# Performance work log

Measured on AMD Instinct MI355X. Metric: run time of the kernel, lower is better.

The kernel has to match this reference:

```python
"""Hybrid parallel-head-group backbone for a diffusion / flow-matching generator.

Each of DEPTH layers: adaLN-modulated RMSNorm -> one combined input projection whose
columns are partitioned among three token mixers running side by side on the same
normalised input (differential attention | chunked spatial-gating MLP | multi-scale
pooling), outputs concatenated over head groups -> one output projection -> gated residual;
then adaLN-modulated RMSNorm -> squared-ReLU MLP -> gated residual. Context tokens form an
un-noised prefix sharing all layer weights, modulated by c_ctx, reading only context.

Inputs: x (BATCH, SEQ, D_MODEL), c (BATCH, D_MODEL), ctx (BATCH, CTX_LEN, D_MODEL),
c_ctx (D_MODEL,), per-layer parameters stacked on a leading DEPTH axis.
Output: latent stream (BATCH, SEQ, D_MODEL).
"""
import math
import jax, jax.numpy as jnp
from jax import lax
import numpy as np


D_MODEL = 1024
BATCH = 8
SEQ = 4096
DEPTH = 4

CTX_LEN = 256
GRID_W = 64
EPS = 1e-6

DA_HEADS = 4
DA_WIDTH = D_MODEL // 2
DA_HEAD_DIM = DA_WIDTH // (2 * DA_HEADS)
ROPE_BASE = 10000.0
Q_BLOCK = 128

CM_GROUPS = 4
CM_WIDTH = D_MODEL // 4
CM_GROUP_DIM = CM_WIDTH // CM_GROUPS
CHUNK = 128

POOL_WINDOWS = (2, 4, 8, 16)
PL_WIDTH = D_MODEL // 4
PL_GROUP_DIM = PL_WIDTH // len(POOL_WINDOWS)

MIX_WIDTH = DA_WIDTH + CM_WIDTH + PL_WIDTH
IN_WIDTH = 3 * DA_WIDTH + 2 * CM_WIDTH + PL_WIDTH
D_FF = 4 * D_MODEL


def rmsnorm(x, g):
    xf = x.astype(jnp.float32)
    y = xf * lax.rsqrt(jnp.mean(xf * xf, axis=-1, keepdims=True) + EPS)
    return (y * g.astype(jnp.float32)).astype(x.dtype)


def modulation(cond, w_ada, b_ada):
    m = jax.nn.silu(cond) @ w_ada + b_ada
    return jnp.split(m, 6, axis=-1)


def modulate(h, shift, scale):
    return h * (1 + scale) + shift


def axial_rope_tables(n_tokens):
    n_rows = n_tokens // GRID_W
    row = jnp.repeat(jnp.arange(n_rows), GRID_W).astype(jnp.float32)
    col = jnp.tile(jnp.arange(GRID_W), n_rows).astype(jnp.float32)
    n_freq = DA_HEAD_DIM // 4
    inv = ROPE_BASE ** (-jnp.arange(n_freq, dtype=jnp.float32) / n_freq)
    ang = jnp.stack([row[:, None] * inv, col[:, None] * inv], axis=1)
    return jnp.cos(ang), jnp.sin(ang)


def apply_axial_rope(x, cos, sin):
    n_freq = x.shape[-1] // 4
    xs = x.astype(jnp.float32).reshape(x.shape[:-1] + (2, 2, n_freq))
    x1 = xs[..., 0, :]
    x2 = xs[..., 1, :]
    c = cos[None, :, None, None]
    s = sin[None, :, None, None]
    out = jnp.stack([x1 * c - x2 * s, x2 * c + x1 * s], axis=-2)
    return out.reshape(x.shape).astype(x.dtype)


def diff_attention(q, k, v, lam):
    scale = DA_HEAD_DIM ** -0.5
    s = jnp.einsum('bqhjd,bkhjd->bhjqk', q, k).astype(jnp.float32) * scale
    p = jax.nn.softmax(s, axis=-1)
    a = p[:, :, 0] - lam * p[:, :, 1]
    return jnp.einsum('bhqk,bkhe->bqhe', a.astype(v.dtype), v)


def latent_diff_attention(ql, kl, vl, kc, vc, lam):
    b, t, h, _, d = ql.shape
    k = jnp.concatenate([kc, kl], axis=1)
    v = jnp.concatenate([vc, vl], axis=1)
    nb = t // Q_BLOCK
    qb = jnp.moveaxis(ql.reshape(b, nb, Q_BLOCK, h, 2, d), 1, 0)
    out = lax.map(lambda qblk: diff_attention(qblk, k, v, lam), qb)
    return jnp.moveaxis(out, 0, 1).reshape(b, t, h, 2 * d)


def chunk_spatial_gating(u, v, g_v, w_s, b_s):
    b, t, _ = v.shape
    n = t // CHUNK
    vn = rmsnorm(v.reshape(b, t, CM_GROUPS, CM_GROUP_DIM), g_v.reshape(CM_GROUPS, CM_GROUP_DIM))
    vn = vn.reshape(b, n, CHUNK, CM_GROUPS, CM_GROUP_DIM)
    vm = jnp.einsum('gpq,bnqgc->bnpgc', w_s, vn) + b_s.T[:, :, None]
    return u * vm.reshape(b, t, CM_WIDTH)


def multiscale_pool(x, w_pool, s_pool):
    b, t, _ = x.shape
    xg = x.reshape(b, t, len(POOL_WINDOWS), PL_GROUP_DIM)
    pos = jnp.arange(t)
    outs = []
    for gi, w in enumerate(POOL_WINDOWS):
        xs = xg[:, :, gi].astype(jnp.float32)
        cs = jnp.concatenate([jnp.zeros_like(xs[:, :1]), jnp.cumsum(xs, axis=1)], axis=1)
        lo = jnp.clip(pos - w // 2, 0, t)
        hi = jnp.clip(pos + (w - w // 2), 0, t)
        mean = (cs[:, hi] - cs[:, lo]) / (hi - lo).astype(jnp.float32)[None, :, None]
        outs.append(mean - xs)
    d = jnp.stack(outs, axis=2).astype(x.dtype)
    y = jnp.einsum('btgc,gce->btge', d, w_pool).reshape(b, t, PL_WIDTH)
    return y * s_pool


def split_projection(h, w_in):
    z = h @ w_in
    b, t, _ = z.shape
    cuts = np.cumsum([DA_WIDTH, DA_WIDTH, DA_WIDTH, CM_WIDTH, CM_WIDTH])
    q, k, v, u, gv, p = jnp.split(z, [int(i) for i in cuts], axis=-1)
    q = q.reshape(b, t, DA_HEADS, 2, DA_HEAD_DIM)
    k = k.reshape(b, t, DA_HEADS, 2, DA_HEAD_DIM)
    v = v.reshape(b, t, DA_HEADS, 2 * DA_HEAD_DIM)
    return q, k, v, u, gv, p


def merge_heads(a, g_sub, lam_init, u, gv, p, g_v, w_s, b_s, w_pool, s_pool, w_out):
    b, t = a.shape[:2]
    a = (rmsnorm(a, g_sub) * (1 - lam_init)).reshape(b, t, DA_WIDTH)
    m_b = chunk_spatial_gating(u, gv, g_v, w_s, b_s)
    m_c = multiscale_pool(p, w_pool, s_pool)
    return jnp.concatenate([a, m_b, m_c], axis=-1) @ w_out


def sq_relu_mlp(h, w1, w2):
    return jnp.square(jax.nn.relu(h @ w1)) @ w2


def setup_inputs(seed: int = 0) -> dict:
    key = jax.random.key(seed)
    ks = jax.random.split(key, 24)
    f32 = jnp.float32
    nrm = lambda k, shape: jax.random.normal(k, shape, f32)
    L = DEPTH
    return {
        'x': nrm(ks[0], (BATCH, SEQ, D_MODEL)),
        'c': nrm(ks[1], (BATCH, D_MODEL)),
        'ctx': nrm(ks[2], (BATCH, CTX_LEN, D_MODEL)),
        'c_ctx': nrm(ks[3], (D_MODEL,)),
        'w_ada': nrm(ks[4], (L, D_MODEL, 6 * D_MODEL)) * (0.5 * D_MODEL ** -0.5),
        'b_ada': nrm(ks[5], (L, 6 * D_MODEL)) * 0.02,
        'g_norm_mix': 1.0 + 0.02 * nrm(ks[6], (L, D_MODEL)),
        'g_norm_mlp': 1.0 + 0.02 * nrm(ks[7], (L, D_MODEL)),
        'w_in': nrm(ks[8], (L, D_MODEL, IN_WIDTH)) * D_MODEL ** -0.5,
        'lam_q1': 0.1 * nrm(ks[9], (L, DA_HEAD_DIM)),
        'lam_k1': 0.1 * nrm(ks[10], (L, DA_HEAD_DIM)),
        'lam_q2': 0.1 * nrm(ks[11], (L, DA_HEAD_DIM)),
        'lam_k2': 0.1 * nrm(ks[12], (L, DA_HEAD_DIM)),
        'g_subln': 1.0 + 0.02 * nrm(ks[13], (L, 2 * DA_HEAD_DIM)),
        'g_vnorm': 1.0 + 0.02 * nrm(ks[14], (L, CM_WIDTH)),
        'w_spatial': nrm(ks[15], (L, CM_GROUPS, CHUNK, CHUNK)) * CHUNK ** -0.5,
        'b_spatial': 1.0 + 0.02 * nrm(ks[16], (L, CM_GROUPS, CHUNK)),
        'w_pool': nrm(ks[17], (L, len(POOL_WINDOWS), PL_GROUP_DIM, PL_GROUP_DIM)) * PL_GROUP_DIM ** -0.5,
        's_pool': 1.0 + 0.02 * nrm(ks[18], (L, PL_WIDTH)),
        'w_out': nrm(ks[19], (L, MIX_WIDTH, D_MODEL)) * MIX_WIDTH ** -0.5,
        'w1': nrm(ks[20], (L, D_MODEL, D_FF)) * D_MODEL ** -0.5,
        'w2': nrm(ks[21], (L, D_FF, D_MODEL)) * D_FF ** -0.5,
        'g_final': 1.0 + 0.02 * nrm(ks[22], (D_MODEL,)),
    }


def reference(x, c, ctx, c_ctx, w_ada, b_ada, g_norm_mix, g_norm_mlp, w_in,
              lam_q1, lam_k1, lam_q2, lam_k2, g_subln, g_vnorm, w_spatial, b_spatial,
              w_pool, s_pool, w_out, w1, w2, g_final):
    xl = x
    xc = ctx
    cos, sin = axial_rope_tables(xl.shape[1])
    for l in range(DEPTH):
        last = l == DEPTH - 1
        lam_init = 0.8 - 0.6 * math.exp(-0.3 * l)
        lam = (jnp.exp(jnp.sum(lam_q1[l].astype(jnp.float32) * lam_k1[l].astype(jnp.float32)))
               - jnp.exp(jnp.sum(lam_q2[l].astype(jnp.float32) * lam_k2[l].astype(jnp.float32)))
               + lam_init)
        sh1, sc1, gt1, sh2, sc2, gt2 = [m[:, None, :] for m in modulation(c, w_ada[l], b_ada[l])]
        csh1, csc1, cgt1, csh2, csc2, cgt2 = modulation(c_ctx, w_ada[l], b_ada[l])

        hl = modulate(rmsnorm(xl, g_norm_mix[l]), sh1, sc1)
        hc = modulate(rmsnorm(xc, g_norm_mix[l]), csh1, csc1)
        ql, kl, vl, ul, gvl, pl = split_projection(hl, w_in[l])
        qc, kc, vc, uc, gvc, pc = split_projection(hc, w_in[l])
        ql = apply_axial_rope(ql, cos, sin)
        kl = apply_axial_rope(kl, cos, sin)
        al = latent_diff_attention(ql, kl, vl, kc, vc, lam)
        mix_l = merge_heads(al, g_subln[l], lam_init, ul, gvl, pl, g_vnorm[l], w_spatial[l],
                            b_spatial[l], w_pool[l], s_pool[l], w_out[l])
        xl = xl + gt1 * mix_l
        if not last:
            ac = diff_attention(qc, kc, vc, lam)
            mix_c = merge_heads(ac, g_subln[l], lam_init, uc, gvc, pc, g_vnorm[l], w_spatial[l],
                                b_spatial[l], w_pool[l], s_pool[l], w_out[l])
            xc = xc + cgt1 * mix_c

        hl = modulate(rmsnorm(xl, g_norm_mlp[l]), sh2, sc2)
        xl = xl + gt2 * sq_relu_mlp(hl, w1[l], w2[l])
        if not last:
            hc = modulate(rmsnorm(xc, g_norm_mlp[l]), csh2, csc2)
            xc = xc + cgt2 * sq_relu_mlp(hc, w1[l], w2[l])
    return rmsnorm(xl, g_final)
```

## Files before the change

### kernel.hip

```cpp
#include <hip/hip_runtime.h>
#include <hip/hip_cooperative_groups.h>
#include <cstdio>
#include <cstdint>
namespace cg = cooperative_groups;
__device__ __forceinline__ int opaque_tid() { int t = threadIdx.x; asm volatile("" : "+v"(t)); return t; }
namespace pg8 {
#define PG8_LAS __attribute__((address_space(3)))
typedef unsigned short bf16_t;
typedef short bf16x8 __attribute__((ext_vector_type(8)));
typedef float f32x4 __attribute__((ext_vector_type(4)));
typedef unsigned u32x4 __attribute__((ext_vector_type(4)));
constexpr int BM = 256, BK = 64, HALF = 128, HTB = HALF * BK * 2  , STAGE_BYTES = 8 * HTB, NXCD = 8, WGM = 8;

__host__ __device__ __forceinline__ int lds_byte(int r, int c) { const int st = (r >> 4) * 2 + (c >> 5), rr = r & 15, cc = c & 31, ob = rr * 64 + cc * 2; return st * 1024 + (ob ^ (((ob >> 9) & 1) << 5)); }
__host__ __device__ __forceinline__ void stage_rc(int b, int& R, int& C) { const int st = b / 1024, sb = b % 1024, swz = sb ^ (((sb >> 9) & 1) << 5); R = (st >> 1) * 16 + swz / 64; C = (st & 1) * 32 + (swz % 64) / 2; }
__host__ __device__ __forceinline__ int perm32(int rho) { const int n = rho >> 4, i = rho & 15; return 8 * (i >> 2) + 4 * n + (i & 3); }

struct Unit { int pm, pn; };
struct Gemm { const bf16_t* A; const bf16_t* Bt; int M, N, K, ld; };

struct StaticOrder {
    int nM, nN, nwg, G, c;
    __host__ __device__ void init(int M, int N, int G_, int c_) { nM = M / BM; nN = N / BM; nwg = nM * nN; G = G_; c = c_; }
    __host__ __device__ bool next(int i, Unit& u) const {
// ... 258 lines not shown
struct EpiSqRelu {
    static constexpr bool PERM = true, AFTER_DRAIN = false;
    bf16* O; int ldc; const float* ssq; const float* bias;
    __device__ __forceinline__ void operator()(const pg8::f32x4 (&acc)[2][2][4][2], const pg8::Unit& u, int wr, int wc, int fr, int fq) const {
        const int row0 = u.pm * 256 + wr * 64 + fr, col0 = u.pn * 256 + wc * 32 + 8 * fq;
        const float* bp = bias + (size_t)((u.pm < ML / 256) ? (u.pm >> 4) : 8) * DFF + col0;
        f32x4 bv[2][2];
#pragma unroll
        for (int bj = 0; bj < 2; ++bj)
#pragma unroll
            for (int n = 0; n < 2; ++n) bv[bj][n] = *(const f32x4*)(bp + bj * 128 + n * 4);
#pragma unroll
        for (int ai = 0; ai < 2; ++ai)
#pragma unroll
            for (int m = 0; m < 4; ++m) { const int row = row0 + ai * 128 + m * 16; bf16* rowp = O + (size_t)row * ldc + col0;
                float rstd;
                { const f32x4* sp = (const f32x4*)(ssq + (size_t)row * 16); const f32x4 a = sp[0] + sp[1] + sp[2] + sp[3]; rstd = rsqrtf(((a[0] + a[1]) + (a[2] + a[3])) * (1.f / DM) + EPS); }
#pragma unroll
                for (int bj = 0; bj < 2; ++bj) {
                    f32x4 v0 = acc[ai][bj][m][0] * rstd + bv[bj][0], v1 = acc[ai][bj][m][1] * rstd + bv[bj][1];
#pragma unroll
                    for (int e = 0; e < 4; ++e) { const float a = fmaxf(v0[e], 0.f), b = fmaxf(v1[e], 0.f); v0[e] = a * a; v1[e] = b * b; }
                    u32x4 w; w.x = cvtpk(v0[0], v0[1]); w.y = cvtpk(v0[2], v0[3]); w.z = cvtpk(v1[0], v1[1]); w.w = cvtpk(v1[2], v1[3]);
                    *(u32x4*)(rowp + bj * 128) = w; } }
    }
};
#ifndef EPIRES_FENCE
#define EPIRES_FENCE
#endif
struct EpiRes {
    static constexpr bool PERM = true, AFTER_DRAIN = false;
    const void* srcL; _Float16* dstL; const void* srcC; _Float16* dstC; int src_f32; const float* gate;
    const float* nxt_g; const float* nxt_sc; bf16* XG; float* ssq;
    __device__ __forceinline__ void operator()(const pg8::f32x4 (&acc)[2][2][4][2], const pg8::Unit& u, int wr, int wc, int fr, int fq) const {
        const bool lat = u.pm < ML / 256;
        const int bidx = lat ? (u.pm >> 4) : 8;
        const float* g = gate + (size_t)bidx * 6144;
        const size_t rbase = lat ? 0 : (size_t)ML * DM;
        const float* src32 = (const float*)(lat ? srcL : srcC) - rbase; const _Float16* src16 = (const _Float16*)(lat ? srcL : srcC) - rbase;
        _Float16* dst = (lat ? dstL : dstC) - rbase;
        const int row0 = u.pm * 256 + wr * 64 + fr, col0 = u.pn * 256 + wc * 32 + 8 * fq;
        const bool has_next = nxt_g != nullptr;
        float ss[2][4];
#pragma unroll
        for (int ai = 0; ai < 2; ++ai)
#pragma unroll
            for (int m = 0; m < 4; ++m) ss[ai][m] = 0.f;
#pragma unroll
        for (int bj = 0; bj < 2; ++bj) { const int col = col0 + bj * 128;
            const f32x4 gv0 = *(const f32x4*)(g + col), gv1 = *(const f32x4*)(g + col + 4);
            f32x4 gm0 = {0.f, 0.f, 0.f, 0.f}, gm1 = {0.f, 0.f, 0.f, 0.f};
            if (has_next) { const float* sc = nxt_sc + (size_t)bidx * 6144 + col;
                gm0 = *(const f32x4*)(nxt_g + col) * (*(const f32x4*)sc + 1.f); gm1 = *(const f32x4*)(nxt_g + col + 4) * (*(const f32x4*)(sc + 4) + 1.f); }
#pragma unroll
            for (int ai = 0; ai < 2; ++ai)
#pragma unroll
                for (int m = 0; m < 4; ++m) { const size_t off = (size_t)(row0 + ai * 128 + m * 16) * DM + col;
                    f32x4 x0, x1;
                    if (src_f32) { x0 = *(const f32x4*)(src32 + off); x1 = *(const f32x4*)(src32 + off + 4); }
                    else { const u32x4 raw = *(const u32x4*)(src16 + off); const u32x2 lo = {raw[0], raw[1]}, hi2 = {raw[2], raw[3]};
                        x0 = __builtin_convertvector(__builtin_bit_cast(h16x4, lo), f32x4); x1 = __builtin_convertvector(__builtin_bit_cast(h16x4, hi2), f32x4); }
                    const f32x4 n0 = x0 + gv0 * acc[ai][bj][m][0], n1 = x1 + gv1 * acc[ai][bj][m][1];
                    { const u32x2 lo = __builtin_bit_cast(u32x2, __builtin_convertvector(n0, h16x4)), hi2 = __builtin_bit_cast(u32x2, __builtin_convertvector(n1, h16x4));
                      *(u32x4*)(dst + off) = (u32x4){lo[0], lo[1], hi2[0], hi2[1]}; }
                    if (has_next) { ss[ai][m] += ((n0[0] * n0[0] + n0[1] * n0[1]) + (n0[2] * n0[2] + n0[3] * n0[3])) + ((n1[0] * n1[0] + n1[1] * n1[1]) + (n1[2] * n1[2] + n1[3] * n1[3]));
                        const f32x4 y0 = n0 * gm0, y1 = n1 * gm1;
                        *(u32x4*)(XG + off) = (u32x4){cvtpk(y0[0], y0[1]), cvtpk(y0[2], y0[3]), cvtpk(y1[0], y1[1]), cvtpk(y1[2], y1[3])}; } }
        }
        if (has_next) {
#pragma unroll
            for (int ai = 0; ai < 2; ++ai)
#pragma unroll
                for (int m = 0; m < 4; ++m) { float v = ss[ai][m]; v += __shfl_xor(v, 16); v += __shfl_xor(v, 32);
                    if (fq == 0) ssq[(size_t)(row0 + ai * 128 + m * 16) * 16 + u.pn * 4 + wc] = v; }
        }
    }
};

struct EpiPartial {
    static constexpr bool PERM = false, AFTER_DRAIN = false;
    float* PART;
    __device__ __forceinline__ void operator()(const pg8::f32x4 (&acc)[2][2][4][2], const pg8::Unit& u, int wr, int wc, int fr, int fq) const {
        const int row0 = u.pm * 256 + wr * 64 + fr, col0 = u.pn * 256 + wc * 32 + 4 * fq;
#pragma unroll
        for (int ai = 0; ai < 2; ++ai)
#pragma unroll
            for (int m = 0; m < 4; ++m)
#pragma unroll
                for (int bj = 0; bj < 2; ++bj)
#pragma unroll
                    for (int n = 0; n < 2; ++n) *(f32x4*)(PART + (size_t)(row0 + ai * 128 + m * 16) * DM + col0 + bj * 128 + n * 16) = acc[ai][bj][m][n];
    }
};
struct OneUnit {
    pg8::Unit u0;
    __device__ __forceinline__ bool next(int i, pg8::Unit& u) const { if (i) return false; u = u0; return true; }
    __device__ __forceinline__ void a_ready(const pg8::Unit&) const {}
    __device__ __forceinline__ void done(const pg8::Unit&) const {}
};
__device__ __forceinline__ void ctx_finalize_phase(_Float16* XC, const float* PART, const float* gate8, const float* nxt_g, const float* nxt_sc8, bf16* H, float* ssq, int lane, int wave) {
    const int gw = blockIdx.x * 8 + wave, NGW = gridDim.x * 8;
    for (int row = gw; row < MC; row += NGW) {
        h16x4* xr = (h16x4*)(XC + (size_t)row * DM) + lane;
        f32x4 v[4]; float s = 0.f;
#pragma unroll
        for (int j = 0; j < 4; ++j) {
            f32x4 a = {0.f, 0.f, 0.f, 0.f};
#pragma unroll
            for (int ks = 0; ks < 8; ++ks) a += *((const f32x4*)(PART + ((size_t)ks * MC + row) * DM) + lane + 64 * j);
            v[j] = __builtin_convertvector(xr[64 * j], f32x4) + *((const f32x4*)gate8 + lane + 64 * j) * a; xr[64 * j] = __builtin_convertvector(v[j], h16x4);
            s += (v[j][0] * v[j][0] + v[j][1] * v[j][1]) + (v[j][2] * v[j][2] + v[j][3] * v[j][3]); }
        const float tot = wave_sum(s);
        u32x2* o = (u32x2*)(H + (size_t)(ML + row) * DM) + lane;
#pragma unroll
        for (int j = 0; j < 4; ++j) { const f32x4 y = v[j] * *((const f32x4*)nxt_g + lane + 64 * j) * (*((const f32x4*)nxt_sc8 + lane + 64 * j) + 1.f);
            u32x2 w; w.x = cvtpk(y[0], y[1]); w.y = cvtpk(y[2], y[3]); o[64 * j] = w; }
        if (lane < 16) ssq[(size_t)(ML + row) * 16 + lane] = (lane == 0) ? tot : 0.f;
    }
}

__device__ __forceinline__ void transpose_item(const float* W, int K, int N, bf16* WT, LAS float* scr, int item, int lane, int perm_lim = 0) {
    const int nblk = N / 32, kb = item / nblk, nb = item % nblk, k0 = 64 * kb, n0 = 32 * nb;
#pragma unroll 8
    for (int i = 0; i < 32; ++i) { const int kk = 2 * i + (lane >> 5); scr[kk * 33 + (lane & 31)] = W[(size_t)(k0 + kk) * N + n0 + (lane & 31)]; }
    asm volatile("s_waitcnt lgkmcnt(0)" ::: "memory");
    const int c = lane & 7;
#pragma unroll
    for (int j = 0; j < 4; ++j) { const int n = (lane >> 3) + 8 * j; const LAS float* s = scr + (8 * c) * 33 + n;
        u32x4 o; o.x = cvtpk(s[0 * 33], s[1 * 33]); o.y = cvtpk(s[2 * 33], s[3 * 33]); o.z = cvtpk(s[4 * 33], s[5 * 33]); o.w = cvtpk(s[6 * 33], s[7 * 33]);
        const int nn = (n0 < perm_lim) ? rope_perm32(n) : n;
        *(u32x4*)(WT + (size_t)(n0 + nn) * K + k0 + 8 * c) = o; }
    asm volatile("s_waitcnt lgkmcnt(0)" ::: "memory");
}

__device__ __forceinline__ void gemv9_item(const float* Wc, int ldw, const LAS float* vec, LAS float* red, float* outc, int ldo, const float* addb, int tid, int lane, int wave, bool perm = false);
__device__ __forceinline__ void transposes_layer(const Params& P, int l, LAS unsigned char* lds, int gw, int NGW, int wave, int lane) {
    unsigned char* ws = P.ws;
    LAS float* scr = (LAS float*)(lds + wave * 16384);
    constexpr int I_IN = (DM / 64) * (INW / 32), I_OUT = (DM / 64) * (DM / 32), I_1 = (DM / 64) * (DFF / 32), I_2 = (DFF / 64) * (DM / 32), I_P = 2;
    constexpr int PER_L = I_IN + I_OUT + I_1 + I_2 + 4 * I_P;
    for (int it = gw; it < PER_L; it += NGW) {
        int r = it;
        if (r < I_IN) { transpose_item(P.w_in + (size_t)l * DM * INW, DM, INW, (bf16*)(ws + OFF_WIN) + (size_t)l * INW * DM, scr, r, lane, 1024); continue; } r -= I_IN;
        if (r < I_OUT) { transpose_item(P.w_out + (size_t)l * DM * DM, DM, DM, (bf16*)(ws + OFF_WOUT) + (size_t)l * DM * DM, scr, r, lane); continue; } r -= I_OUT;
        if (r < I_1) { transpose_item(P.w1 + (size_t)l * DM * DFF, DM, DFF, (bf16*)(ws + OFF_W1) + (size_t)l * DFF * DM, scr, r, lane); continue; } r -= I_1;
        if (r < I_2) { transpose_item(P.w2 + (size_t)l * DFF * DM, DFF, DM, (bf16*)(ws + OFF_W2) + (size_t)l * DM * DFF, scr, r, lane); continue; } r -= I_2;
        const int g = r / I_P; r %= I_P;
        transpose_item(P.w_pool + (size_t)(l * 4 + g) * 4096, 64, 64, (bf16*)(ws + OFF_WPT) + (size_t)(l * 4 + g) * 4096, scr, r, lane);
    }
}
__device__ __forceinline__ void prologue(const Params& P, LAS unsigned char* lds, int tid, int lane, int wave) {
    unsigned char* ws = P.ws;
    const int G = gridDim.x, gw = blockIdx.x * 8 + wave, NGW = G * 8;
    transposes_layer(P, 0, lds, gw, NGW, wave, lane);
    {
        bf16* wsp = (bf16*)(ws + OFF_WSP);
        for (int i = blockIdx.x * NTHR + tid; i < DEPTH * 4 * 128 * 128 / 4; i += G * NTHR) {
            const f32x4 v = *(const f32x4*)(P.w_sp + (size_t)i * 4); u32x2 o; o.x = cvtpk(v[0], v[1]); o.y = cvtpk(v[2], v[3]); *(u32x2*)(wsp + (size_t)i * 4) = o; }
    }
    if (blockIdx.x == (unsigned)(G - 1)) {
        float* cosT = (float*)(ws + OFF_TAB); float* sinT = cosT + 1024; float* lam = cosT + 2048;
        for (int idx = tid; idx < 1024; idx += NTHR) {
            const int pos = idx >> 4, i = idx & 15;
            const float inv = __builtin_amdgcn_exp2f(-(float)i * (13.287712379549449f / 16.0f));
            const double rev0 = (double)pos * (double)inv * 0.15915494309189535; const float rev = (float)(rev0 - floor(rev0));
            cosT[idx] = __builtin_amdgcn_cosf(rev); sinT[idx] = __builtin_amdgcn_sinf(rev);
        }
        if (tid < DEPTH) {
            const int l = tid; float s1 = 0.f, s2 = 0.f;
            for (int i = 0; i < 64; ++i) { s1 += P.lq1[l * 64 + i] * P.lk1[l * 64 + i]; s2 += P.lq2[l * 64 + i] * P.lk2[l * 64 + i]; }
            const float lam_init = 0.8f - 0.6f * expf(-0.3f * (float)l);
            lam[l] = expf(s1) - expf(s2) + lam_init;
        }
    }
    __syncthreads();
    {
        LAS float* vec = (LAS float*)lds; LAS float* red = (LAS float*)(lds + 1024 * 12 * 4);
        for (int i = tid; i < 9 * 1024; i += NTHR) { const int j = i >> 10, k = i & 1023; const float v = (j < 8) ? P.c[j * 1024 + k] : P.c_ctx[k]; vec[k * 12 + j] = v / (1.f + __expf(-v)); }
        __syncthreads();
        float* mod = (float*)(ws + OFF_MOD);
        for (int it = blockIdx.x; it < DEPTH * 48; it += G) {
            const int l = it / 48, n0 = (it % 48) * 128;
            gemv9_item(P.w_ada + (size_t)l * DM * 6144 + n0, 6144, vec, red, mod + (size_t)l * 9 * 6144 + n0, 6144, P.b_ada + l * 6144 + n0, tid, lane, wave);
        }
    }
}

__device__ __forceinline__ void gemv9_item(const float* Wc  , int ldw, const LAS float* vec, LAS float* red, float* outc  , int ldo, const float* addb  , int tid, int lane, int wave, bool perm) {
    f32x2_t a[9];
#pragma unroll
    for (int j = 0; j < 9; ++j) a[j] = (f32x2_t){0.f, 0.f};
    const int k0 = wave * 128; const float* W = Wc + 2 * lane;
#pragma unroll 1
    for (int kb = 0; kb < 128; kb += 32) {
        f32x2_t w[32];
#pragma unroll
        for (int i = 0; i < 32; ++i) w[i] = *(const f32x2_t*)(W + (size_t)(k0 + kb + i) * ldw);
#pragma unroll
        for (int i = 0; i < 32; ++i) {
            if ((i & 3) == 0) asm volatile("" ::: "memory");
            const LAS f32x4* vp = (const LAS f32x4*)(vec + (k0 + kb + i) * 12); const f32x4 v0 = vp[0], v1 = vp[1], v2 = vp[2];
            a[0] += w[i] * v0[0]; a[1] += w[i] * v0[1]; a[2] += w[i] * v0[2]; a[3] += w[i] * v0[3]; a[4] += w[i] * v1[0]; a[5] += w[i] * v1[1]; a[6] += w[i] * v1[2]; a[7] += w[i] * v1[3]; a[8] += w[i] * v2[0]; }
    }
#pragma unroll
    for (int j = 0; j < 9; ++j) *(LAS f32x2_t*)(red + (wave * 9 + j) * 128 + 2 * lane) = a[j];
    __syncthreads();
    for (int idx = tid; idx < 9 * 128; idx += NTHR) { const int j = idx >> 7, ln = idx & 127; float sacc = 0.f;
#pragma unroll
        for (int w_ = 0; w_ < 8; ++w_) sacc += red[(w_ * 9 + j) * 128 + ln];
        const int lo_ = perm ? ((ln & 96) + rope_perm32(ln & 31)) : ln;
        outc[(size_t)j * ldo + lo_] = sacc + (addb ? addb[ln] : 0.f); }
    __syncthreads();
}
__device__ __forceinline__ void bias_layer(const Params& P, int l, LAS unsigned char* lds, int first, int stride, int tid, int lane, int wave) {
    unsigned char* ws = P.ws;
    const float* mod = (const float*)(ws + OFF_MOD);
    LAS float* vec = (LAS float*)lds; LAS float* red = (LAS float*)(lds + 1024 * 12 * 4);
    for (int r = first; r < 50; r += stride) {
        const bool isin = r < 18; const int cb = isin ? r : r - 18;
        const float* sh = mod + (size_t)l * 9 * 6144 + (isin ? 0 : 3) * 1024;
        for (int i = tid; i < 9 * 1024; i += NTHR) { const int j = i >> 10, k = i & 1023; vec[k * 12 + j] = sh[(size_t)j * 6144 + k]; }
        __syncthreads();
        if (isin) gemv9_item(P.w_in + (size_t)l * DM * INW + cb * 128, INW, vec, red, (float*)(ws + OFF_BIN) + (size_t)l * 9 * INW + cb * 128, INW, nullptr, tid, lane, wave, cb * 128 < 1024);
        else gemv9_item(P.w1 + (size_t)l * DM * DFF + cb * 128, DFF, vec, red, (float*)(ws + OFF_B1) + (size_t)l * 9 * DFF + cb * 128, DFF, nullptr, tid, lane, wave);
    }
}
__device__ __forceinline__ void prep_phase(const Params& P, LAS unsigned char* lds, int tid, int lane, int wave) {
    unsigned char* ws = P.ws;
    const float* mod = (const float*)(ws + OFF_MOD);
    LAS float* vec = (LAS float*)lds; LAS float* red = (LAS float*)(lds + 1024 * 12 * 4);
    for (int l = 0; l < DEPTH; ++l) bias_layer(P, l, lds, (blockIdx.x + 192 * l) % gridDim.x, gridDim.x, tid, lane, wave);
    const int gw = blockIdx.x * 8 + wave, NGW = gridDim.x * 8;
    bf16* H = (bf16*)(ws + OFF_H); float* ssq = (float*)(ws + OFF_SSQ);
    f32x4 gv[4];
#pragma unroll
    for (int j = 0; j < 4; ++j) gv[j] = *((const f32x4*)P.g_mix + lane + 64 * j);
    for (int row = gw; row < MT; row += NGW) {
        const float* xr = row < ML ? P.x + (size_t)row * DM : P.ctx + (size_t)(row - ML) * DM;
        const int bidx = row < ML ? (row >> 12) : 8;
        const float* sc = mod + (size_t)bidx * 6144 + 1024;
        f32x4 v[4]; float s = 0.f;
#pragma unroll
        for (int j = 0; j < 4; ++j) { v[j] = *((const f32x4*)xr + lane + 64 * j); s += (v[j][0] * v[j][0] + v[j][1] * v[j][1]) + (v[j][2] * v[j][2] + v[j][3] * v[j][3]); }
        const float tot = wave_sum(s);
        u32x2* o = (u32x2*)(H + (size_t)row * DM) + lane;
#pragma unroll
        for (int j = 0; j < 4; ++j) { const f32x4 scv = *((const f32x4*)sc + lane + 64 * j);
            const f32x4 y = v[j] * gv[j] * (scv + 1.f); u32x2 w; w.x = cvtpk(y[0], y[1]); w.y = cvtpk(y[2], y[3]); o[64 * j] = w; }
        if (lane < 16) ssq[(size_t)row * 16 + lane] = (lane == 0) ? tot : 0.f;
    }
}
__device__ __forceinline__ void final_norm_phase(const _Float16* xl, float* out, const float* g, int lane, int wave) {
    const int gw = blockIdx.x * 8 + wave, NGW = gridDim.x * 8;
    f32x4 gv[4];
#pragma unroll
    for (int j = 0; j < 4; ++j) gv[j] = *((const f32x4*)g + lane + 64 * j);
    for (int row = gw; row < ML; row += NGW) {
        const h16x4* xr = (const h16x4*)(xl + (size_t)row * DM) + lane; f32x4* orow = (f32x4*)(out + (size_t)row * DM) + lane;
        f32x4 v[4]; float s = 0.f;
#pragma unroll
        for (int j = 0; j < 4; ++j) { v[j] = __builtin_convertvector(xr[64 * j], f32x4); s += (v[j][0] * v[j][0] + v[j][1] * v[j][1]) + (v[j][2] * v[j][2] + v[j][3] * v[j][3]); }
        const float rstd = rsqrtf(wave_sum(s) * (1.f / DM) + EPS);
#pragma unroll
        for (int j = 0; j < 4; ++j) orow[64 * j] = v[j] * rstd * gv[j];
    }
}

constexpr int AT_KV = 0;
constexpr int AT_WS = 65536;
constexpr int AT_EX = 67584;
constexpr float THR = 8.f;

__device__ __forceinline__ void glds16(const void* gsrc, unsigned lds_dst) { unsigned keep;
    asm volatile("s_mov_b32 %0, m0\n\ts_mov_b32 m0, %2\n\ts_nop 0\n\tglobal_load_lds_dwordx4 %1, off\n\ts_mov_b32 m0, %0" : "=&s"(keep) : "v"(gsrc), "s"(lds_dst) : "memory"); }
__device__ __forceinline__ s16x4 vtr(const LAS unsigned char* p) { return __builtin_bit_cast(s16x4, __builtin_amdgcn_ds_read_tr16_b64_v4i16((LAS s16x4*)p)); }

__device__ __forceinline__ void attn_unit(const bf16* Z, bf16* MIX, int qrow0, int h, int ka, int nta, int kb, int ntb, float lam, float post, const float* gsub, LAS unsigned char* lds, int tid, int lane, int wave) {
    const int r32 = lane & 31, hi = lane >> 5, comp = wave >> 2, rg = wave & 3;
    const int NT = nta + ntb;
    const unsigned lds0 = (unsigned)(size_t)lds;
    unsigned ksrc[2], vsrc[2], kdst[2], vdst[2];
#pragma unroll
    for (int u = 0; u < 2; ++u) { const int bk = wave + 8 * u;
        { const int cmp = bk >> 3, j = bk & 7, kl = lane >> 3, c = (lane & 7) ^ kl; ksrc[u] = (unsigned)((8 * j + kl) * INW + 512 + h * 128 + cmp * 64 + c * 8); kdst[u] = (unsigned)(cmp * 8192 + j * 1024); }
        { const int db = bk >> 2, p = bk & 3, kl = lane >> 2, ch = lane & 3; vsrc[u] = (unsigned)((16 * p + kl) * INW + 1024 + h * 128 + db * 32 + ch * 8); vdst[u] = (unsigned)(32768 + db * 4096 + p * 1024); } }
#define AT_ROW(t) (((t) < nta) ? ka + 64 * (t) : kb + 64 * ((t) - nta))
#define AT_DMAK(t, buf) do { const bf16* rb_ = Z + (size_t)AT_ROW(t) * INW; _Pragma("unroll") for (int u = 0; u < 2; ++u) glds16(rb_ + ksrc[u], (unsigned)__builtin_amdgcn_readfirstlane(lds0 + (buf) * 16384 + kdst[u])); } while (0)
#define AT_DMAV(t, buf) do { const bf16* rb_ = Z + (size_t)AT_ROW(t) * INW; _Pragma("unroll") for (int u = 0; u < 2; ++u) glds16(rb_ + vsrc[u], (unsigned)__builtin_amdgcn_readfirstlane(lds0 + (buf) * 16384 + vdst[u])); } while (0)
#define AT_WAITBAR() do { asm volatile("s_waitcnt vmcnt(0)" ::: "memory"); __syncthreads(); } while (0)
    AT_DMAK(0, 0); AT_DMAK(1, 1); AT_DMAV(0, 0);
    bf16x8 qr[4];
    { const bf16* qp = Z + (size_t)(qrow0 + rg * 32 + r32) * INW + h * 128 + comp * 64 + hi * 8;
#pragma unroll
      for (int d0 = 0; d0 < 4; ++d0) qr[d0] = *(const bf16x8*)(qp + d0 * 16); }
    AT_WAITBAR();
    LAS float* wsf = (LAS float*)(lds + AT_WS) + wave * 64;
    f32x16 o[4];
#pragma unroll
    for (int d = 0; d < 4; ++d) o[d] = f32x16{};
    f32x16 negm = f32x16{};
    float mhat = 0.f, lsum = 0.f;
    const int koff = comp * 8192 + r32 * 128;
    const int voff = 32768 + ((lane >> 4) & 1) * 32 + (lane & 3) * 8 + (4 * hi + ((lane & 15) >> 2)) * 64;
    f32x16 C0, C1, P0, P1;
#define AT_ROWMAX(rm) do { float a_ = fmaxf(fmaxf(C0[0], C0[1]), C1[0]), b_ = fmaxf(fmaxf(C0[2], C0[3]), C1[1]); a_ = fmaxf(fmaxf(a_, C1[2]), C1[3]); \
        _Pragma("unroll") for (int r = 4; r < 16; r += 4) { a_ = fmaxf(fmaxf(a_, C0[r]), C0[r + 1]); b_ = fmaxf(fmaxf(b_, C0[r + 2]), C0[r + 3]); a_ = fmaxf(fmaxf(a_, C1[r]), C1[r + 1]); b_ = fmaxf(fmaxf(b_, C1[r + 2]), C1[r + 3]); } \
        rm = fmaxf(a_, b_); rm = fmaxf(rm, __shfl_xor(rm, 32)); } while (0)
// ... 225 lines not shown
    for (int i = 0; i < 3; ++i) { const int idx = tid + NTHR * i; prow[i] = idx >> 3; const int ch = idx & 7, pos = pos0 - 8 + prow[i];
        pv[i] = (u32x4){0u, 0u, 0u, 0u};
        if (idx < 144 * 8 && pos >= 0 && pos < TS) pv[i] = *(const u32x4*)(Z + (size_t)(tok0 - 8 + prow[i]) * INW + 2048 + g * 64 + ch * 8); }
    bf16x8 Ag[8];
#pragma unroll
    for (int s_ = 0; s_ < 8; ++s_) Ag[s_] = *(const bf16x8*)(Wsp_lg + (size_t)(rb * 32 + r32) * 128 + 16 * s_ + 8 * hi);
    {
        float x[16];
#pragma unroll
        for (int i = 0; i < 4; ++i) { x[2 * i] = bflo(ga[i]); x[2 * i + 1] = bfhi(ga[i]); x[8 + 2 * i] = bflo(gb[i]); x[8 + 2 * i + 1] = bfhi(gb[i]); }
        float ss = 0.f;
#pragma unroll
        for (int i = 0; i < 16; ++i) ss += x[i] * x[i];
        ss += __shfl_xor(ss, 1); ss += __shfl_xor(ss, 2);
        const float rstd = rsqrtf(ss * (1.f / 64.f) + EPS);
#pragma unroll
        for (int i = 0; i < 16; ++i) vnT[(cq * 16 + i) * 136 + q] = f2bf(x[i] * rstd * gv_l[g * 64 + cq * 16 + i]);
        *(LAS u32x4*)(uT + q * 72 + cq * 16) = ua; *(LAS u32x4*)(uT + q * 72 + cq * 16 + 8) = ub;
#pragma unroll
        for (int i = 0; i < 3; ++i) { const int idx = tid + NTHR * i; if (idx < 144 * 8) *(LAS u32x4*)(pt + prow[i] * 72 + (idx & 7) * 8) = pv[i]; }
    }
    __syncthreads();
    {
        const int t = q, w = 2 << g, half = w >> 1, pos = pos0 + t;
        const int lo = max(pos - half, 0), hi_ = min(pos + half, TS);
        const float rc = 1.f / (float)(hi_ - lo);
        float sum[16];
#pragma unroll
        for (int i = 0; i < 16; ++i) sum[i] = 0.f;
        for (int k = 0; k < w; ++k) { const LAS bf16* rp = pt + (t + 8 - half + k) * 72 + cq * 16;
            const u32x4 a = *(const LAS u32x4*)rp, b = *(const LAS u32x4*)(rp + 8);
#pragma unroll
            for (int i = 0; i < 4; ++i) { sum[2 * i] += bflo(a[i]); sum[2 * i + 1] += bfhi(a[i]); sum[8 + 2 * i] += bflo(b[i]); sum[8 + 2 * i + 1] += bfhi(b[i]); } }
        const LAS bf16* xp = pt + (t + 8) * 72 + cq * 16;
        const u32x4 a = *(const LAS u32x4*)xp, b = *(const LAS u32x4*)(xp + 8);
        float x[16];
#pragma unroll
        for (int i = 0; i < 4; ++i) { x[2 * i] = bflo(a[i]); x[2 * i + 1] = bfhi(a[i]); x[8 + 2 * i] = bflo(b[i]); x[8 + 2 * i + 1] = bfhi(b[i]); }
        u32x4 o0, o1;
#pragma unroll
        for (int i = 0; i < 4; ++i) { o0[i] = cvtpk(sum[2 * i] * rc - x[2 * i], sum[2 * i + 1] * rc - x[2 * i + 1]); o1[i] = cvtpk(sum[8 + 2 * i] * rc - x[8 + 2 * i], sum[8 + 2 * i + 1] * rc - x[8 + 2 * i + 1]); }
        *(LAS u32x4*)(dT + t * 72 + cq * 16) = o0; *(LAS u32x4*)(dT + t * 72 + cq * 16 + 8) = o1;
    }
    {
        f32x16 acc = f32x16{};
#pragma unroll
        for (int s_ = 0; s_ < 8; ++s_) { const bf16x8 B = *(const LAS bf16x8*)(vnT + (cb * 32 + r32) * 136 + 16 * s_ + 8 * hi); acc = __builtin_amdgcn_mfma_f32_32x32x16_bf16(Ag[s_], B, acc, 0, 0, 0); }
        const int c = cb * 32 + r32;
#pragma unroll
        for (int r = 0; r < 16; ++r) { const int p = rb * 32 + crow(r, hi);
            og[p * 72 + c] = f2bf((acc[r] + bsp_lg[p]) * bf2f(uT[p * 72 + c])); }
    }
    __syncthreads();
    {
        f32x16 acc = f32x16{};
#pragma unroll
        for (int s_ = 0; s_ < 4; ++s_) {
            const bf16x8 A = *(const LAS bf16x8*)(dT + (rb * 32 + r32) * 72 + 16 * s_ + 8 * hi);
            const bf16x8 B = *(const bf16x8*)(WpT_lg + (size_t)(cb * 32 + r32) * 64 + 16 * s_ + 8 * hi);
            acc = __builtin_amdgcn_mfma_f32_32x32x16_bf16(A, B, acc, 0, 0, 0); }
        const int e = cb * 32 + r32; const float sp = sp_l[g * 64 + e];
#pragma unroll
        for (int r = 0; r < 16; ++r) op[(rb * 32 + crow(r, hi)) * 72 + e] = f2bf(acc[r] * sp);
    }
    __syncthreads();
    {
        bf16* mrow = MIX + (size_t)(tok0 + q) * DM + g * 64 + cq * 16;
        *(u32x4*)(mrow + 512) = *(const LAS u32x4*)(og + q * 72 + cq * 16); *(u32x4*)(mrow + 512 + 8) = *(const LAS u32x4*)(og + q * 72 + cq * 16 + 8);
        *(u32x4*)(mrow + 768) = *(const LAS u32x4*)(op + q * 72 + cq * 16); *(u32x4*)(mrow + 768 + 8) = *(const LAS u32x4*)(op + q * 72 + cq * 16 + 8);
    }
}

#define XB_TMO      128
#define XB_XCNT(j)  (256  + 64 * (j))
#define XB_XSUB(j)  (1280 + 64 * (j))
#define XB_XGEN(j)  (2304 + 64 * (j))
#define XB_TOP      3328
#define XB_TOPGEN   3392
#define XCD_BAR_WORDS 3456
#define XB_SPIN_CAP (1u << 18)

__device__ __forceinline__ unsigned xb_ld(unsigned* p)              { return __hip_atomic_load(p, __ATOMIC_RELAXED, __HIP_MEMORY_SCOPE_AGENT); }
__device__ __forceinline__ unsigned xb_add(unsigned* p, unsigned v) { return __hip_atomic_fetch_add(p, v, __ATOMIC_RELAXED, __HIP_MEMORY_SCOPE_AGENT); }
__device__ __forceinline__ unsigned xb_xcc_id() { return (unsigned)__builtin_amdgcn_s_getreg((3 << 11) | 20) & 0xFu; }
#define XB_SPIN(cond, bar) do { unsigned _sp = 0; while (cond) { __builtin_amdgcn_s_sleep(1); \
    if ((++_sp & 255u) == 0u) { if (xb_ld(&(bar)[XB_TMO])) break; if (_sp > XB_SPIN_CAP) { atomicAdd(&(bar)[XB_TMO], 1u); break; } } } } while (0)

struct XcdBarrier {
    unsigned* bar; unsigned x;
    volatile LAS unsigned* st;
};

__device__ __forceinline__ XcdBarrier xcd_barrier_post(unsigned* bar, volatile LAS unsigned* st) {
    XcdBarrier b; b.bar = bar; b.x = xb_xcc_id(); b.st = st;
    if (threadIdx.x == 0) (void)xb_add(&bar[XB_XCNT(b.x)], 1u);
    return b;
}
__device__ __forceinline__ void xcd_barrier_complete(unsigned* bar, unsigned x, unsigned& nloc, unsigned& nx) {
    const unsigned G = gridDim.x * gridDim.y * gridDim.z;
    unsigned sum, cnt, mine, sp = 0u;
    for (;;) {
        sum = 0u; cnt = 0u; mine = 0u;
#pragma unroll
        for (unsigned j = 0; j < 16; ++j) { const unsigned c = xb_ld(&bar[XB_XCNT(j)]); sum += c; cnt += (c > 0u) ? 1u : 0u; mine = (j == x) ? c : mine; }
        if (sum == G) break;
        __builtin_amdgcn_s_sleep(1);
        if ((++sp & 255u) == 0u) { if (xb_ld(&bar[XB_TMO])) break; if (sp > XB_SPIN_CAP) { atomicAdd(&bar[XB_TMO], 1u); break; } }
    }
    nloc = mine > 0u ? mine : 1u; nx = cnt > 0u ? cnt : 1u;
}

__device__ __forceinline__ void xcd_barrier(const XcdBarrier& b) {
    asm volatile("s_waitcnt vmcnt(0)" ::: "memory");
    __syncthreads();
    if (threadIdx.x == 0) {
        unsigned* bar = b.bar;
        __builtin_amdgcn_s_waitcnt(0);
        unsigned nloc = b.st[0], nx = b.st[1];
        if (nloc == 0u) { xcd_barrier_complete(bar, b.x, nloc, nx); b.st[0] = nloc; b.st[1] = nx; }
        const unsigned old = xb_add(&bar[XB_XSUB(b.x)], 1u);
        const unsigned gen = old / nloc;
        if (old + 1u == (gen + 1u) * nloc) {
            __builtin_amdgcn_fence(__ATOMIC_RELEASE, "agent");
            asm volatile("s_waitcnt vmcnt(0)" ::: "memory");
            const unsigned og = xb_add(&bar[XB_TOP], 1u);
            const unsigned tg = og / nx;
            if (og + 1u == (tg + 1u) * nx) xb_add(&bar[XB_TOPGEN], 1u);
            else XB_SPIN(xb_ld(&bar[XB_TOPGEN]) == tg, bar);
            __builtin_amdgcn_fence(__ATOMIC_ACQUIRE, "agent");
            xb_add(&bar[XB_XGEN(b.x)], 1u);
            asm volatile("s_waitcnt vmcnt(0)" ::: "memory");
        } else {
            XB_SPIN(xb_ld(&bar[XB_XGEN(b.x)]) == gen, bar);
            __builtin_amdgcn_fence(__ATOMIC_ACQUIRE, "agent");
            asm volatile("s_waitcnt vmcnt(0)" ::: "memory");
        }
    }
    __syncthreads();
}

__global__ void __launch_bounds__(NTHR, 2) fwd_megakernel(Params P) {
    extern __shared__ __attribute__((aligned(16))) unsigned char lds_raw[];
    LAS unsigned char* lds = (LAS unsigned char*)lds_raw;
    cg::grid_group grid = cg::this_grid();
    const int G = gridDim.x, bid = blockIdx.x;
#define TLW const int tid = opaque_tid(), lane = tid & 63, wave = __builtin_amdgcn_readfirstlane(tid >> 6); (void)tid; (void)lane; (void)wave
    unsigned char* ws = P.ws;
    float* mod = (float*)(ws + OFF_MOD);
    const float* cosT = (const float*)(ws + OFF_TAB); const float* sinT = cosT + 1024; const float* lamv = cosT + 2048;
    bf16* H = (bf16*)(ws + OFF_H); bf16* Z = (bf16*)(ws + OFF_Z); bf16* MIX = (bf16*)(ws + OFF_MIX); bf16* HID = (bf16*)(ws + OFF_HID);
    _Float16* XC = (_Float16*)(ws + OFF_XC); _Float16* XL = (_Float16*)(ws + OFF_XL);

    {   TLW;
        if (bid == 0) for (int i = tid; i < XCD_BAR_WORDS; i += NTHR) ((unsigned*)(ws + OFF_BAR))[i] = 0u;
        if (tid < 16) ((LAS unsigned*)(lds + LDS_BYTES - 64))[tid] = 0u;
        __syncthreads();
    }
#ifndef NO_PRO
    { TLW; prologue(P, lds, tid, lane, wave); }
#endif
    grid.sync();
    const XcdBarrier xbar = xcd_barrier_post((unsigned*)(ws + OFF_BAR), (volatile LAS unsigned*)(lds + LDS_BYTES - 64));
#define GRID_BAR() xcd_barrier(xbar)
    float* SSQ = (float*)(ws + OFF_SSQ);
    { TLW; prep_phase(P, lds, tid, lane, wave); }
    GRID_BAR();

    for (int l = 0; l < DEPTH; ++l) {
        const bool last = (l == DEPTH - 1);
        const void* xl_src = (l == 0) ? (const void*)P.x : (const void*)XL;
        const void* xc_src = (l == 0) ? (const void*)P.ctx : (const void*)XC;
        const float* mod_l = mod + (size_t)l * 9 * 6144;
        {
            pg8::Gemm g{H, (const bf16*)(ws + OFF_WIN) + (size_t)l * INW * DM, MT, INW, DM, DM}; pg8::StaticOrder S; S.init(MT, INW, G, bid);
            EpiInProj E{Z, cosT, sinT, SSQ, (const float*)(ws + OFF_BIN) + (size_t)l * 9 * INW};
#ifndef NO_G1
            pg8::gemm_phase<EpiInProj, pg8::StaticOrder, true, true>(lds, g, S, E);
#endif
        }
        GRID_BAR();
        {
            TLW;
            const float lam = lamv[l];
            const float lam_init = 0.8f - 0.6f * expf(-0.3f * (float)l);
            const float post = 1.f - lam_init;
            const float* gsub = P.g_sub + l * 128;
            const int n_lat = NB * 4 * (SEQ / 128);
            const int n_ctx = last ? 0 : NB * 4 * (CTXL / 128);
#ifndef NO_ATTN
            const int vcu = (G % 8 == 0) ? (bid % 8) * (G / 8) + bid / 8 : bid;
            for (int u = vcu; u < n_lat + n_ctx; u += G) {
                if (u < n_lat) { const int b = u >> 7, h = (u >> 5) & 3, qb = u & 31;
                    attn_unit(Z, MIX, b * SEQ + qb * 128, h, ML + b * CTXL, CTXL / 64, b * SEQ, SEQ / 64, lam, post, gsub, lds, tid, lane, wave);
                } else { const int v = u - n_lat, b = v >> 3, h = (v >> 1) & 3, qb = v & 1;
                    attn_unit(Z, MIX, ML + b * CTXL + qb * 128, h, ML + b * CTXL, CTXL / 64, 0, 0, lam, post, gsub, lds, tid, lane, wave); }
            }
#endif
#ifndef NO_SMALL
            const int nblk = (last ? ML : MT) / 128;
            for (int it = bid; it < nblk * 4; it += G) {
                const int tb = it >> 2, g = it & 3;
                small_item(Z, MIX, tb * 128, g, (const bf16*)(ws + OFF_WSP) + (size_t)(l * 4 + g) * 16384, P.b_sp + (l * 4 + g) * 128, P.g_v + l * 256,
                           (const bf16*)(ws + OFF_WPT) + (size_t)(l * 4 + g) * 4096, P.s_pool + l * 256, lds, tid, lane, wave);
            }
#endif
        }
        GRID_BAR();
        const int Mrows = last ? ML : MT;
        {
            pg8::Gemm g{MIX, (const bf16*)(ws + OFF_WOUT) + (size_t)l * DM * DM, Mrows, DM, DM, DM}; pg8::StaticOrder S; S.init(Mrows, DM, G, bid);
            EpiRes E{xl_src, XL, xc_src, XC, (l == 0) ? 1 : 0, mod_l + 2 * 1024, P.g_mlp + l * DM, mod_l + 4 * 1024, H, SSQ};
#ifndef NO_G2
            pg8::gemm_phase<EpiRes, pg8::StaticOrder, true, true>(lds, g, S, E);
#endif
        }
        if (!last) {
            TLW; __syncthreads();
            if (G == 256) { if (bid >= 32) transposes_layer(P, l + 1, lds, (bid - 32) * 8 + wave, 224 * 8, wave, lane); }
            else transposes_layer(P, l + 1, lds, bid * 8 + wave, G * 8, wave, lane);
        }
        GRID_BAR();
        {
            pg8::Gemm g{H, (const bf16*)(ws + OFF_W1) + (size_t)l * DFF * DM, Mrows, DFF, DM, DM}; pg8::StaticOrder S; S.init(Mrows, DFF, G, bid);
            EpiSqRelu E{HID, DFF, SSQ, (const float*)(ws + OFF_B1) + (size_t)l * 9 * DFF};
#ifndef NO_G3
            pg8::gemm_phase<EpiSqRelu, pg8::StaticOrder, true, true>(lds, g, S, E);
#endif
        }
        GRID_BAR();
        {
            pg8::Gemm g{HID, (const bf16*)(ws + OFF_W2) + (size_t)l * DM * DFF, ML, DM, DFF, DFF}; pg8::StaticOrder S; S.init(ML, DM, G, bid);
            EpiRes E{XL, XL, XC, XC, 0, mod_l + 5 * 1024, last ? (const float*)nullptr : P.g_mix + (l + 1) * DM, mod_l + 9 * 6144 + 1 * 1024, H, SSQ};
#ifndef NO_G4
            pg8::gemm_phase<EpiRes, pg8::StaticOrder, true, true>(lds, g, S, E);
#endif
        }
        if (!last) {
            for (int su = bid; su < 256; su += G) {
                const int tile = su >> 3, ks = su & 7;
                pg8::Gemm g{HID + (size_t)ML * DFF + ks * 512, (const bf16*)(ws + OFF_W2) + (size_t)l * DM * DFF + ks * 512, MC, DM, 512, DFF};
                OneUnit S{{tile >> 2, tile & 3}};
                EpiPartial E{P.out + (size_t)ks * MC * DM};
                pg8::gemm_phase<EpiPartial, OneUnit, false, true>(lds, g, S, E);
            }
            GRID_BAR();
            { TLW; ctx_finalize_phase(XC, (const float*)P.out, mod_l + 8 * 6144 + 5 * 1024, P.g_mix + (l + 1) * DM, mod_l + 9 * 6144 + 8 * 6144 + 1 * 1024, H, SSQ, lane, wave); }
        }
        GRID_BAR();
    }
    { TLW; final_norm_phase(XL, P.out, P.g_final, lane, wave); }
}

extern "C" void kernel_launch(void* const* d_in, const int* in_sizes, int n_in, void* d_out, int out_size, void* d_ws, size_t ws_size, hipStream_t stream) {
    static int grid_blocks = 0;
    if (grid_blocks == 0) {
        if (n_in != 23 || ws_size < WS_NEED) { fprintf(stderr, "kernel_launch: unexpected n_in %d or ws_size %zu (need %zu)\n", n_in, ws_size, (size_t)WS_NEED); grid_blocks = -1; return; }
        int dev = 0, cus = 0, per_cu = 0;
        hipGetDevice(&dev);
        hipDeviceGetAttribute(&cus, hipDeviceAttributeMultiprocessorCount, dev);
        if (hipFuncSetAttribute((const void*)fwd_megakernel, hipFuncAttributeMaxDynamicSharedMemorySize, LDS_BYTES) != hipSuccess) { fprintf(stderr, "kernel_launch: hipFuncSetAttribute failed\n"); grid_blocks = -1; return; }
        hipOccupancyMaxActiveBlocksPerMultiprocessor(&per_cu, (const void*)fwd_megakernel, NTHR, LDS_BYTES);
        if (per_cu < 1) { fprintf(stderr, "kernel_launch: occupancy query says %d blocks per CU\n", per_cu); per_cu = 1; }
        (void)hipGetLastError();
        grid_blocks = cus * per_cu;
    }
    if (grid_blocks < 0) return;
    Params p{};
    const float** pp = (const float**)&p;
    for (int i = 0; i < 23; ++i) pp[i] = (const float*)d_in[i];
    p.out = (float*)d_out; p.ws = (unsigned char*)d_ws;
    void* args[] = {&p};
    hipError_t e = hipLaunchCooperativeKernel((const void*)fwd_megakernel, dim3(grid_blocks), dim3(NTHR), args, LDS_BYTES, stream);
    if (e != hipSuccess) fprintf(stderr, "cooperative launch failed: %s (grid %d)\n", hipGetErrorString(e), grid_blocks);
}
```

Measured before the change: 5.996 ms.

## Fuse context out-projection into mixer phase via per-batch counters; hoist weight transposes

Transposes for all layers now run in the prologue, so the per-layer transposes no longer sit after the output projection. When the grid has 256 blocks and the layer is not the last, context attention and context small-mixer items run first and each signals a per-batch atomic counter. Blocks 224 and up then wait on those counters and compute the context rows of the output projection while other blocks are still busy with latent attention. The later output-projection phase therefore only covers latent rows. This adds spin-wait synchronisation with a timeout escape and extra counter words to zero, and it relies on the hard-coded grid size and item mapping being correct.

```diff
diff --git a/kernel.hip b/kernel.hip
--- a/kernel.hip
+++ b/kernel.hip
@@ -434,7 +434,7 @@
 __device__ __forceinline__ void prologue(const Params& P, LAS unsigned char* lds, int tid, int lane, int wave) {
     unsigned char* ws = P.ws;
     const int G = gridDim.x, gw = blockIdx.x * 8 + wave, NGW = G * 8;
-    transposes_layer(P, 0, lds, gw, NGW, wave, lane);
+    for (int l = 0; l < DEPTH; ++l) transposes_layer(P, l, lds, gw, NGW, wave, lane);
     {
         bf16* wsp = (bf16*)(ws + OFF_WSP);
         for (int i = blockIdx.x * NTHR + tid; i < DEPTH * 4 * 128 * 128 / 4; i += G * NTHR) {
@@ -966,7 +966,8 @@
     _Float16* XC = (_Float16*)(ws + OFF_XC); _Float16* XL = (_Float16*)(ws + OFF_XL);
 
     {   TLW;
-        if (bid == 0) for (int i = tid; i < XCD_BAR_WORDS; i += NTHR) ((unsigned*)(ws + OFF_BAR))[i] = 0u;
+        static_assert(XCD_BAR_WORDS == 3456, "context hand-off counters sit at word 3456 + 128");
+        if (bid == 0) for (int i = tid; i < XCD_BAR_WORDS + 128 + 2048; i += NTHR) ((unsigned*)(ws + OFF_BAR))[i] = 0u;
         if (tid < 16) ((LAS unsigned*)(lds + LDS_BYTES - 64))[tid] = 0u;
         __syncthreads();
     }
@@ -975,7 +976,7 @@
 #endif
     grid.sync();
     const XcdBarrier xbar = xcd_barrier_post((unsigned*)(ws + OFF_BAR), (volatile LAS unsigned*)(lds + LDS_BYTES - 64));
-#define GRID_BAR() xcd_barrier(xbar)
+#define GRID_BAR() do { XcdBarrier xb_ = xbar; asm volatile("" : "+s"(xb_.bar)); xcd_barrier(xb_); } while (0)
     float* SSQ = (float*)(ws + OFF_SSQ);
     { TLW; prep_phase(P, lds, tid, lane, wave); }
     GRID_BAR();
@@ -1002,36 +1003,56 @@
             const int n_lat = NB * 4 * (SEQ / 128);
             const int n_ctx = last ? 0 : NB * 4 * (CTXL / 128);
 #ifndef NO_ATTN
+            const bool fuse_ctx = (!last && G == 256);
+            unsigned* cntb = (unsigned*)(ws + OFF_BAR) + 3456 + 128 + 64 * (l * 8);
+#define CTX_SIGNAL(b_) do { asm volatile("s_waitcnt vmcnt(0)" ::: "memory"); __syncthreads(); \
+                if (tid == 0) { __builtin_amdgcn_fence(__ATOMIC_RELEASE, "agent"); asm volatile("s_waitcnt vmcnt(0)" ::: "memory"); \
+                    __hip_atomic_fetch_add(cntb + 64 * (b_), 1u, __ATOMIC_RELAXED, __HIP_MEMORY_SCOPE_AGENT); } } while (0)
             const int vcu = (G % 8 == 0) ? (bid % 8) * (G / 8) + bid / 8 : bid;
-            for (int u = vcu; u < n_lat + n_ctx; u += G) {
-                if (u < n_lat) { const int b = u >> 7, h = (u >> 5) & 3, qb = u & 31;
-                    attn_unit(Z, MIX, b * SEQ + qb * 128, h, ML + b * CTXL, CTXL / 64, b * SEQ, SEQ / 64, lam, post, gsub, lds, tid, lane, wave);
-                } else { const int v = u - n_lat, b = v >> 3, h = (v >> 1) & 3, qb = v & 1;
-                    attn_unit(Z, MIX, ML + b * CTXL + qb * 128, h, ML + b * CTXL, CTXL / 64, 0, 0, lam, post, gsub, lds, tid, lane, wave); }
+            const bf16* wsp_l = (const bf16*)(ws + OFF_WSP) + (size_t)l * 4 * 16384; const bf16* wpt_l = (const bf16*)(ws + OFF_WPT) + (size_t)l * 4 * 4096;
+#define SMALL_ITEM(it_) do { const int tb_ = (it_) >> 2, g_ = (it_) & 3; \
+                small_item(Z, MIX, tb_ * 128, g_, wsp_l + (size_t)g_ * 16384, P.b_sp + (l * 4 + g_) * 128, P.g_v + l * 256, wpt_l + (size_t)g_ * 4096, P.s_pool + l * 256, lds, tid, lane, wave); } while (0)
+            if (fuse_ctx) {
+                if (vcu < 64) { const int v = vcu, b = v >> 3, h = (v >> 1) & 3, qb = v & 1;
+                    attn_unit(Z, MIX, ML + b * CTXL + qb * 128, h, ML + b * CTXL, CTXL / 64, 0, 0, lam, post, gsub, lds, tid, lane, wave); CTX_SIGNAL(b); }
+                if (bid >= 128 && bid < 192) { const int it = 1024 + (bid - 128); SMALL_ITEM(it); CTX_SIGNAL(((it >> 2) - ML / 128) >> 1); }
+                for (int u = vcu; u < n_lat; u += G) { const int b = u >> 7, h = (u >> 5) & 3, qb = u & 31;
+                    attn_unit(Z, MIX, b * SEQ + qb * 128, h, ML + b * CTXL, CTXL / 64, b * SEQ, SEQ / 64, lam, post, gsub, lds, tid, lane, wave); }
+                if (bid < 224) for (int it = bid; it < 1024; it += 224) SMALL_ITEM(it);
+            } else {
+                for (int u = vcu; u < n_lat + n_ctx; u += G) {
+                    if (u < n_lat) { const int b = u >> 7, h = (u >> 5) & 3, qb = u & 31;
+                        attn_unit(Z, MIX, b * SEQ + qb * 128, h, ML + b * CTXL, CTXL / 64, b * SEQ, SEQ / 64, lam, post, gsub, lds, tid, lane, wave);
+                    } else { const int v = u - n_lat, b = v >> 3, h = (v >> 1) & 3, qb = v & 1;
+                        attn_unit(Z, MIX, ML + b * CTXL + qb * 128, h, ML + b * CTXL, CTXL / 64, 0, 0, lam, post, gsub, lds, tid, lane, wave); }
+                }
+                const int nblk = (last ? ML : MT) / 128;
+                for (int it = bid; it < nblk * 4; it += G) SMALL_ITEM(it);
             }
+#undef SMALL_ITEM
 #endif
-#ifndef NO_SMALL
-            const int nblk = (last ? ML : MT) / 128;
-            for (int it = bid; it < nblk * 4; it += G) {
-                const int tb = it >> 2, g = it & 3;
-                small_item(Z, MIX, tb * 128, g, (const bf16*)(ws + OFF_WSP) + (size_t)(l * 4 + g) * 16384, P.b_sp + (l * 4 + g) * 128, P.g_v + l * 256,
-                           (const bf16*)(ws + OFF_WPT) + (size_t)(l * 4 + g) * 4096, P.s_pool + l * 256, lds, tid, lane, wave);
+            if (fuse_ctx && bid >= 224) {
+                const int ci = bid - 224, b = ci >> 2, pn = ci & 3;
+                if (tid == 0) { unsigned sp_ = 0;
+                    while (__hip_atomic_load(cntb + 64 * b, __ATOMIC_RELAXED, __HIP_MEMORY_SCOPE_AGENT) < 16u) { __builtin_amdgcn_s_sleep(4); if (++sp_ > (1u << 22)) break; }
+                    __builtin_amdgcn_fence(__ATOMIC_ACQUIRE, "agent"); asm volatile("s_waitcnt vmcnt(0)" ::: "memory"); }
+                __syncthreads();
+                pg8::Gemm g{MIX, (const bf16*)(ws + OFF_WOUT) + (size_t)l * DM * DM, MT, DM, DM, DM};
+                OneUnit S{{ML / 256 + b, pn}};
+                EpiRes E{xl_src, XL, xc_src, XC, (l == 0) ? 1 : 0, mod_l + 2 * 1024, P.g_mlp + l * DM, mod_l + 4 * 1024, H, SSQ};
+                pg8::gemm_phase<EpiRes, OneUnit, false, true>(lds, g, S, E);
             }
-#endif
+#undef CTX_SIGNAL
         }
         GRID_BAR();
         const int Mrows = last ? ML : MT;
         {
-            pg8::Gemm g{MIX, (const bf16*)(ws + OFF_WOUT) + (size_t)l * DM * DM, Mrows, DM, DM, DM}; pg8::StaticOrder S; S.init(Mrows, DM, G, bid);
+            const int Mo = (last || G == 256) ? ML : MT;
+            pg8::Gemm g{MIX, (const bf16*)(ws + OFF_WOUT) + (size_t)l * DM * DM, Mo, DM, DM, DM}; pg8::StaticOrder S; S.init(Mo, DM, G, bid);
             EpiRes E{xl_src, XL, xc_src, XC, (l == 0) ? 1 : 0, mod_l + 2 * 1024, P.g_mlp + l * DM, mod_l + 4 * 1024, H, SSQ};
 #ifndef NO_G2
             pg8::gemm_phase<EpiRes, pg8::StaticOrder, true, true>(lds, g, S, E);
 #endif
-        }
-        if (!last) {
-            TLW; __syncthreads();
-            if (G == 256) { if (bid >= 32) transposes_layer(P, l + 1, lds, (bid - 32) * 8 + wave, 224 * 8, wave, lane); }
-            else transposes_layer(P, l + 1, lds, bid * 8 + wave, G * 8, wave, lane);
         }
         GRID_BAR();
         {
```

After: 5.955 ms. Within noise of the previous version (-0.7%).
